# Kernel optimization log

Measured on AMD Instinct MI355X. Metric: run time of the kernel, lower is better.

Reference implementation:

```python
"""Hybrid streaming-encoder trunk: DEPTH post-norm (DeepNorm) layers, each with parallel head groups.

Each layer:
  u = h @ W_in  (one combined input projection, columns split into [pool group | ssm group])
  pool group (4 channel groups): trailing causal means over 2/4/8/16 frames minus the frame itself,
      per-group linear map, learned per-channel scale (PoolFormer style)
  ssm group (32 channel groups of 16): each group drives one 64-dim complex-diagonal state (S5 style,
      ZOH discretisation, associative scan over time), y = Re(C s) + D u, then GELU + GLU
  h = LayerNorm(alpha*h + concat(pool, ssm) @ W_out)
  r = alpha*h + SwiGLU(h)
  h = LayerNorm(r + sigmoid(r @ W_gate) * (p[i] @ W_ple))   (per-layer input embedding)

Inputs:  x (BATCH, SEQ, D_MODEL) float32, p (DEPTH, BATCH, SEQ, PLE_DIM) float32, per-layer stacked weights.
Output:  (BATCH, SEQ, D_MODEL).
"""
import math
import jax, jax.numpy as jnp
from jax import lax

D_MODEL = 1024
BATCH = 32
SEQ = 2048
DEPTH = 4

PLE_DIM = 256
MIX_WIDTH = D_MODEL
POOL_WIDTH = MIX_WIDTH // 2
SSM_WIDTH = MIX_WIDTH - POOL_WIDTH
POOL_WINDOWS = (2, 4, 8, 16)
POOL_GROUP = POOL_WIDTH // len(POOL_WINDOWS)
SSM_GROUP_CH = 16
SSM_GROUPS = SSM_WIDTH // SSM_GROUP_CH
SSM_STATE = 64
DT_MIN = 1e-3
DT_MAX = 1e-1
A_RE_MAX = -1e-4
_FF_RAW = -(-(8 * D_MODEL) // 3)
D_FF = -(-_FF_RAW // 256) * 256
DEEPNORM_ALPHA = (2.0 * DEPTH) ** 0.25
DEEPNORM_BETA = (8.0 * DEPTH) ** -0.25
LN_EPS = 1e-5


def layer_norm(x, g, b):
    xf = x.astype(jnp.float32)
    mu = jnp.mean(xf, axis=-1, keepdims=True)
    var = jnp.mean(jnp.square(xf - mu), axis=-1, keepdims=True)
    y = (xf - mu) * lax.rsqrt(var + LN_EPS) * g.astype(jnp.float32) + b.astype(jnp.float32)
    return y.astype(x.dtype)


def multiscale_pool(u, w, b, scale):
    """u: (B,S,POOL_WIDTH); w: (4,POOL_GROUP,POOL_GROUP); b, scale: (POOL_WIDTH,)."""
    bsz, s, _ = u.shape
    uf = u.astype(jnp.float32)
    pos = jnp.arange(1, s + 1, dtype=jnp.float32)[None, :, None]
    outs = []
    for g, win in enumerate(POOL_WINDOWS):
        ug = uf[..., g * POOL_GROUP:(g + 1) * POOL_GROUP]
        c = jnp.cumsum(ug, axis=1)
        lag = jnp.pad(c[:, :-win], ((0, 0), (win, 0), (0, 0)))
        mean = (c - lag) / jnp.minimum(pos, float(win))
        outs.append(mean - ug)
    z = jnp.stack(outs, axis=2)
    y = jnp.einsum('bsgc,gcd->bsgd', z, w.astype(jnp.float32)).reshape(bsz, s, POOL_WIDTH)
    return (y + b.astype(jnp.float32)) * scale.astype(jnp.float32)


def s5_mixer(u, a_re, a_im, log_dt, b_re, b_im, c_re, c_im, d, glu_w, glu_b):
    """u: (B,S,SSM_WIDTH). a_*: (G,N); log_dt: (G,); b_*: (G,N,16); c_*: (G,16,N); d: (SSM_WIDTH,)."""
    bsz, s, _ = u.shape
    f32 = jnp.float32
    uf = u.astype(f32)
    ug = uf.reshape(bsz, s, SSM_GROUPS, SSM_GROUP_CH)
    lam = lax.complex(jnp.minimum(a_re.astype(f32), A_RE_MAX), a_im.astype(f32))
    dt = jnp.exp(log_dt.astype(f32))[:, None]
    lam_bar = jnp.exp(lam * dt)
    b_mat = lax.complex(b_re.astype(f32), b_im.astype(f32))
    b_bar = ((lam_bar - 1.0) / lam)[..., None] * b_mat
    bu = lax.complex(jnp.einsum('bsgc,gnc->bsgn', ug, jnp.real(b_bar)),
                     jnp.einsum('bsgc,gnc->bsgn', ug, jnp.imag(b_bar)))
    a_seq = jnp.broadcast_to(lam_bar, (1, s) + lam_bar.shape)

    def combine(left, right):
        a_l, x_l = left
        a_r, x_r = right
        return a_r * a_l, a_r * x_l + x_r

    _, states = lax.associative_scan(combine, (a_seq, bu), axis=1)
    y = (jnp.einsum('bsgn,gcn->bsgc', jnp.real(states), c_re.astype(f32))
         - jnp.einsum('bsgn,gcn->bsgc', jnp.imag(states), c_im.astype(f32)))
    y = y.reshape(bsz, s, SSM_WIDTH) + d.astype(f32) * uf
    y = jax.nn.gelu(y)
    return y * jax.nn.sigmoid(y @ glu_w.astype(f32) + glu_b.astype(f32))


def setup_inputs(seed: int = 0) -> dict:
    key = jax.random.key(seed)
    ks = jax.random.split(key, 27)
    L, D, M, H = DEPTH, D_MODEL, MIX_WIDTH, D_FF
    G, N, C = SSM_GROUPS, SSM_STATE, SSM_GROUP_CH
    nrm = lambda k, shape, std: jax.random.normal(k, shape, jnp.float32) * std
    xavier = lambda fi, fo: math.sqrt(2.0 / (fi + fo))
    n_idx = jnp.arange(N, dtype=jnp.float32)
    return {
        "x": nrm(ks[0], (BATCH, SEQ, D), 1.0),
        "p": nrm(ks[1], (L, BATCH, SEQ, PLE_DIM), 1.0),
        "w_in": nrm(ks[2], (L, D, M), D ** -0.5),
        "pool_w": nrm(ks[3], (L, len(POOL_WINDOWS), POOL_GROUP, POOL_GROUP), POOL_GROUP ** -0.5),
        "pool_b": nrm(ks[4], (L, POOL_WIDTH), 0.01),
        "pool_scale": 1.0 + nrm(ks[5], (L, POOL_WIDTH), 0.02),
        "ssm_a_re": -0.5 + nrm(ks[6], (L, G, N), 0.01),
        "ssm_a_im": math.pi * n_idx[None, None, :] + nrm(ks[7], (L, G, N), 0.01),
        "ssm_log_dt": jax.random.uniform(ks[8], (L, G), jnp.float32, math.log(DT_MIN), math.log(DT_MAX)),
        "ssm_b_re": nrm(ks[9], (L, G, N, C), (2.0 * C) ** -0.5),
        "ssm_b_im": nrm(ks[10], (L, G, N, C), (2.0 * C) ** -0.5),
        "ssm_c_re": nrm(ks[11], (L, G, C, N), N ** -0.5),
        "ssm_c_im": nrm(ks[12], (L, G, C, N), N ** -0.5),
        "ssm_d": nrm(ks[13], (L, SSM_WIDTH), 1.0),
        "ssm_glu_w": nrm(ks[14], (L, SSM_WIDTH, SSM_WIDTH), SSM_WIDTH ** -0.5),
        "ssm_glu_b": nrm(ks[15], (L, SSM_WIDTH), 0.01),
        "w_out": nrm(ks[16], (L, M, D), xavier(M, D) * DEEPNORM_BETA),
        "ln1_g": 1.0 + nrm(ks[17], (L, D), 0.02),
        "ln1_b": nrm(ks[18], (L, D), 0.01),
        "ffn_w1": nrm(ks[19], (L, D, H), xavier(D, H)),
        "ffn_w3": nrm(ks[20], (L, D, H), xavier(D, H)),
        "ffn_w2": nrm(ks[21], (L, H, D), xavier(H, D) * DEEPNORM_BETA),
        "ple_w": nrm(ks[22], (L, PLE_DIM, D), xavier(PLE_DIM, D) * DEEPNORM_BETA),
        "ple_gate_w": nrm(ks[23], (L, D, D), D ** -0.5),
        "ln2_g": 1.0 + nrm(ks[24], (L, D), 0.02),
        "ln2_b": nrm(ks[25], (L, D), 0.01),
    }


def reference(x, p, w_in, pool_w, pool_b, pool_scale, ssm_a_re, ssm_a_im, ssm_log_dt,
              ssm_b_re, ssm_b_im, ssm_c_re, ssm_c_im, ssm_d, ssm_glu_w, ssm_glu_b,
              w_out, ln1_g, ln1_b, ffn_w1, ffn_w3, ffn_w2, ple_w, ple_gate_w, ln2_g, ln2_b):
    h = x
    for i in range(DEPTH):
        u = h @ w_in[i]
        y_pool = multiscale_pool(u[..., :POOL_WIDTH], pool_w[i], pool_b[i], pool_scale[i])
        y_ssm = s5_mixer(u[..., POOL_WIDTH:], ssm_a_re[i], ssm_a_im[i], ssm_log_dt[i],
                         ssm_b_re[i], ssm_b_im[i], ssm_c_re[i], ssm_c_im[i], ssm_d[i],
                         ssm_glu_w[i], ssm_glu_b[i])
        mix = jnp.concatenate([y_pool, y_ssm], axis=-1).astype(h.dtype) @ w_out[i]
        h = layer_norm(DEEPNORM_ALPHA * h + mix, ln1_g[i], ln1_b[i])
        f = (jax.nn.silu(h @ ffn_w1[i]) * (h @ ffn_w3[i])) @ ffn_w2[i]
        r = DEEPNORM_ALPHA * h + f
        e = (p[i] @ ple_w[i]) * jax.nn.sigmoid(r @ ple_gate_w[i])
        h = layer_norm(r + e, ln2_g[i], ln2_b[i])
    return h
```

## Files before the change

kernel.hip:

```cpp
#include <hip/hip_runtime.h>
#include <hip/hip_cooperative_groups.h>
#include <cstdio>
namespace cg = cooperative_groups;

#define LAS __attribute__((address_space(3)))
typedef unsigned short bf16_t;
typedef short bf16x8 __attribute__((ext_vector_type(8)));
typedef float f32x4 __attribute__((ext_vector_type(4)));
typedef float f32x2 __attribute__((ext_vector_type(2)));
typedef unsigned u32x4 __attribute__((ext_vector_type(4)));

constexpr int T_ = 65536, D_ = 1024, H_ = 2816, NL_ = 4, SEQ_ = 2048, PLE_ = 256;
constexpr float ALPHA = 1.6817928305074290f;
constexpr float LN_EPS = 1e-5f;
constexpr int LDS_BYTES = 144 * 1024;

constexpr size_t MiB = (size_t)1 << 20;
constexpr size_t WS_WIN = 0, WS_WOUT = 8 * MiB, WS_GATE = 16 * MiB, WS_GLU = 24 * MiB, WS_PLE = 26 * MiB, WS_W13 = 28 * MiB, WS_W2 = 72 * MiB,
                 WS_WCOMB = 94 * MiB, WS_CVEC = 102 * MiB, WS_STATS = 103 * MiB, WS_LBP = 107 * MiB, WS_BBAR = 112 * MiB, WS_KMAT = 113 * MiB,
                 WS_PG = 121 * MiB, WS_LOC = 153 * MiB, WS_BAUG = 169 * MiB, WS_X1 = 241 * MiB, WS_X2 = 369 * MiB, WS_PB = 497 * MiB, WS_BIG = 625 * MiB,
                 WS_STATS2 = 977 * MiB, WS_END = 993 * MiB;
constexpr size_t BIG_AAUG = 0, BIG_Q = 72 * MiB, BIG_YG = 136 * MiB, BIG_MIX = 200 * MiB, BIG_E = 0;
constexpr size_t WS_BAR = WS_CVEC + 768 * 1024;
constexpr int CVEC_PER_LAYER = 2 * 1024 + 2 * 5632;

struct Params { const float* in[26]; float* out; unsigned char* ws; };

__device__ __forceinline__ bf16_t f2bf(float f) { unsigned u = __float_as_uint(f); u += 0x7FFFu + ((u >> 16) & 1u); return (bf16_t)(u >> 16); }
__device__ __forceinline__ float bf2f(bf16_t b) { return __uint_as_float(((unsigned)b) << 16); }
__device__ __forceinline__ unsigned cvt_pk(float lo, float hi) { unsigned r; asm volatile("v_cvt_pk_bf16_f32 %0, %1, %2" : "=v"(r) : "v"(lo), "v"(hi)); return r; }
__device__ __forceinline__ float bflo(unsigned w) { return __uint_as_float(w << 16); }
__device__ __forceinline__ float bfhi(unsigned w) { return __uint_as_float(w & 0xffff0000u); }
__device__ __forceinline__ u32x4 pack8(const f32x4 a, const f32x4 b) { u32x4 w; w.x = cvt_pk(a[0], a[1]); w.y = cvt_pk(a[2], a[3]); w.z = cvt_pk(b[0], b[1]); w.w = cvt_pk(b[2], b[3]); return w; }
__device__ __forceinline__ void unpack8(const u32x4 w, f32x4& a, f32x4& b) { a = (f32x4){bflo(w.x), bfhi(w.x), bflo(w.y), bfhi(w.y)}; b = (f32x4){bflo(w.z), bfhi(w.z), bflo(w.w), bfhi(w.w)}; }
typedef unsigned u32x2 __attribute__((ext_vector_type(2)));
__device__ __forceinline__ void hl_store(bf16_t* X, signed char* LO, size_t off, const f32x4 va, const f32x4 vb) {
    const unsigned t0 = __float_as_uint(va[0]) + 0x8000u, t1 = __float_as_uint(va[1]) + 0x8000u, t2 = __float_as_uint(va[2]) + 0x8000u, t3 = __float_as_uint(va[3]) + 0x8000u;
    const unsigned t4 = __float_as_uint(vb[0]) + 0x8000u, t5 = __float_as_uint(vb[1]) + 0x8000u, t6 = __float_as_uint(vb[2]) + 0x8000u, t7 = __float_as_uint(vb[3]) + 0x8000u;
    u32x4 w; w.x = __builtin_amdgcn_perm(t1, t0, 0x07060302u); w.y = __builtin_amdgcn_perm(t3, t2, 0x07060302u); w.z = __builtin_amdgcn_perm(t5, t4, 0x07060302u); w.w = __builtin_amdgcn_perm(t7, t6, 0x07060302u);
    u32x2 l; l.x = __builtin_amdgcn_perm(t1, t0, 0x0c0c0501u) | __builtin_amdgcn_perm(t3, t2, 0x05010c0cu); l.y = __builtin_amdgcn_perm(t5, t4, 0x0c0c0501u) | __builtin_amdgcn_perm(t7, t6, 0x05010c0cu);
    *(u32x4*)(X + off) = w; *(u32x2*)(LO + off) = l;
}
__device__ __forceinline__ void hl_decode(const u32x4 w, const u32x2 l, f32x4& va, f32x4& vb) {
    va[0] = __uint_as_float(__builtin_amdgcn_perm(w.x, l.x, 0x0504000cu) - 0x7f80u); va[1] = __uint_as_float(__builtin_amdgcn_perm(w.x, l.x, 0x0706010cu) - 0x7f80u);
    va[2] = __uint_as_float(__builtin_amdgcn_perm(w.y, l.x, 0x0504020cu) - 0x7f80u); va[3] = __uint_as_float(__builtin_amdgcn_perm(w.y, l.x, 0x0706030cu) - 0x7f80u);
    vb[0] = __uint_as_float(__builtin_amdgcn_perm(w.z, l.y, 0x0504000cu) - 0x7f80u); vb[1] = __uint_as_float(__builtin_amdgcn_perm(w.z, l.y, 0x0706010cu) - 0x7f80u);
    vb[2] = __uint_as_float(__builtin_amdgcn_perm(w.w, l.y, 0x0504020cu) - 0x7f80u); vb[3] = __uint_as_float(__builtin_amdgcn_perm(w.w, l.y, 0x0706030cu) - 0x7f80u);
}
__device__ __forceinline__ void hl_load(const bf16_t* X, const signed char* LO, size_t off, f32x4& va, f32x4& vb) { hl_decode(*(const u32x4*)(X + off), *(const u32x2*)(LO + off), va, vb); }
__device__ __forceinline__ float sigmoidf_(float v) { return __builtin_amdgcn_rcpf(1.0f + __expf(-v)); }
__device__ __forceinline__ float gelu_tanh(float y) { const float z = 1.5957691216057308f * (y + 0.044715f * y * y * y); return y * sigmoidf_(z); }

#define XB_TMO      128
#define XB_XCNT(j)  (256  + 64 * (j))
#define XB_XSUB(j)  (1280 + 64 * (j))
#define XB_XGEN(j)  (2304 + 64 * (j))
#define XB_TOP      3328
#define XB_TOPGEN   3392
#define XCD_BAR_WORDS 3456
#define XB_SPIN_CAP (1u << 18)
__device__ __forceinline__ unsigned xb_ld(unsigned* p)              { return __hip_atomic_load(p, __ATOMIC_RELAXED, __HIP_MEMORY_SCOPE_AGENT); }
__device__ __forceinline__ unsigned xb_add(unsigned* p, unsigned v) { return __hip_atomic_fetch_add(p, v, __ATOMIC_RELAXED, __HIP_MEMORY_SCOPE_AGENT); }
__device__ __forceinline__ unsigned xb_xcc_id() { return (unsigned)__builtin_amdgcn_s_getreg((3 << 11) | 20) & 0xFu; }
#define XB_SPIN(cond, bar) do { unsigned _sp = 0; while (cond) { __builtin_amdgcn_s_sleep(1); \
    if ((++_sp & 255u) == 0u) { if (xb_ld(&(bar)[XB_TMO])) break; if (_sp > XB_SPIN_CAP) { atomicAdd(&(bar)[XB_TMO], 1u); break; } } } } while (0)
struct XcdBarrier { unsigned* bar; unsigned x; volatile LAS unsigned* st; };
__device__ __forceinline__ XcdBarrier xcd_barrier_post(unsigned* bar, volatile LAS unsigned* st) {
    XcdBarrier b; b.bar = bar; b.x = xb_xcc_id(); b.st = st;
    if (threadIdx.x == 0) (void)xb_add(&bar[XB_XCNT(b.x)], 1u);
    return b;
}
__device__ __forceinline__ void xcd_barrier_complete(unsigned* bar, unsigned x, unsigned& nloc, unsigned& nx) {
    const unsigned G = gridDim.x * gridDim.y * gridDim.z;
    unsigned sum, cnt, mine, sp = 0u;
    for (;;) {
        sum = 0u; cnt = 0u; mine = 0u;
#pragma unroll
        for (unsigned j = 0; j < 16; ++j) { const unsigned c = xb_ld(&bar[XB_XCNT(j)]); sum += c; cnt += (c > 0u) ? 1u : 0u; mine = (j == x) ? c : mine; }
        if (sum == G) break;
        __builtin_amdgcn_s_sleep(1);
        if ((++sp & 255u) == 0u) { if (xb_ld(&bar[XB_TMO])) break; if (sp > XB_SPIN_CAP) { atomicAdd(&bar[XB_TMO], 1u); break; } }
    }
    nloc = mine > 0u ? mine : 1u; nx = cnt > 0u ? cnt : 1u;
}
__device__ __forceinline__ void xcd_barrier(const XcdBarrier& b) {
    asm volatile("s_waitcnt vmcnt(0)" ::: "memory");
    __syncthreads();
    if (threadIdx.x == 0) {
        unsigned* bar = b.bar;
        __builtin_amdgcn_s_waitcnt(0);
        unsigned nloc = b.st[0], nx = b.st[1];
        if (nloc == 0u) { xcd_barrier_complete(bar, b.x, nloc, nx); b.st[0] = nloc; b.st[1] = nx; }
        const unsigned old = xb_add(&bar[XB_XSUB(b.x)], 1u);
        const unsigned gen = old / nloc;
        if (old + 1u == (gen + 1u) * nloc) {
            __builtin_amdgcn_fence(__ATOMIC_RELEASE, "agent");
            asm volatile("s_waitcnt vmcnt(0)" ::: "memory");
            const unsigned og = xb_add(&bar[XB_TOP], 1u);
            const unsigned tg = og / nx;
            if (og + 1u == (tg + 1u) * nx) xb_add(&bar[XB_TOPGEN], 1u);
            else XB_SPIN(xb_ld(&bar[XB_TOPGEN]) == tg, bar);
            __builtin_amdgcn_fence(__ATOMIC_ACQUIRE, "agent");
// ... 210 lines not shown
#pragma unroll
            for (int r = 0; r < 8; ++r) {
                if (r + 1 < 8) GLU_LOAD(r + 1, (r + 1) & 1);
                __builtin_amdgcn_sched_barrier(0);
                const int ai = r >> 2, m = r & 3, s = r & 1;
                BJLOOP { f32x4 ya, yb; unpack8(yw[s][bj], ya, yb);
                    f32x4 ga = acc[ai][bj][m][0] + ba[bj], gb = acc[ai][bj][m][1] + bb[bj];
#pragma unroll
                    for (int j = 0; j < 4; ++j) { ga[j] = ya[j] * sigmoidf_(ga[j]); gb[j] = yb[j] * sigmoidf_(gb[j]); }
                    acc[ai][bj][m][0] = ga; acc[ai][bj][m][1] = gb; }
                PIN(ai, m); asm volatile("" ::: "memory"); __builtin_amdgcn_sched_barrier(0);
            }
#undef GLU_LOAD
        }
        asm volatile("" : "+v"(fr), "+v"(fq) :: "memory");
        BJLOOP { const int c0 = COL_OF(u, bj);
            ROWLOOP { const int row = ROW_OF(u, ai, m); *(u32x4*)(MIX + (size_t)row * 1024 + 512 + c0) = pack8(acc[ai][bj][m][0], acc[ai][bj][m][1]); FENCE2; } }
    }
};
__device__ __forceinline__ void stats_publish(LAS unsigned char* red, float* st, const Acc& acc, const Unit& u, int wr, int wc, int fr, int fq) {
    LAS f32x2* R = (LAS f32x2*)red + wr * 512;
#pragma unroll
    for (int ai = 0; ai < 2; ++ai)
#pragma unroll
        for (int m = 0; m < 4; ++m) { float s = 0.f, ss = 0.f;
#pragma unroll
            for (int bj = 0; bj < 2; ++bj) { const f32x4 va = acc[ai][bj][m][0], vb = acc[ai][bj][m][1];
                s += (va[0] + va[1]) + (va[2] + va[3]) + (vb[0] + vb[1]) + (vb[2] + vb[3]);
                ss += (va[0] * va[0] + va[1] * va[1]) + (va[2] * va[2] + va[3] * va[3]) + (vb[0] * vb[0] + vb[1] * vb[1]) + (vb[2] * vb[2] + vb[3] * vb[3]); }
            s += __shfl_xor(s, 16); s += __shfl_xor(s, 32); ss += __shfl_xor(ss, 16); ss += __shfl_xor(ss, 32);
            if (fq == 0) R[((ai * 4 + m) * 16 + fr) * 4 + wc] = (f32x2){s, ss}; }
    asm volatile("s_waitcnt lgkmcnt(0)" ::: "memory"); __builtin_amdgcn_s_barrier(); asm volatile("" ::: "memory");
    const int lane = fq * 16 + fr;
    if (lane < 32) { const int rl = wc * 32 + lane; const f32x2 a = R[rl * 4], b = R[rl * 4 + 1], c = R[rl * 4 + 2], d = R[rl * 4 + 3];
        const int ai = rl >> 6, m = (rl >> 4) & 3, f = rl & 15; const int row = u.pm * BM + ai * HALF + wr * 64 + m * 16 + f;
        *(f32x2*)(st + ((size_t)row * 4 + u.pn) * 2) = (f32x2){(a.x + b.x) + (c.x + d.x), (a.y + b.y) + (c.y + d.y)}; }
}
template <bool STATS, bool SRC32>
struct EpiRes {
    const float* src32; const bf16_t* srcX; const float* st_in; const float* gam; const float* bet; int ln; bf16_t* X; signed char* LO; float* st_out; LAS unsigned char* red;
    __device__ __forceinline__ void operator()(Acc& acc, const Unit& u, int wr, int wc, int fr, int fq) const {
        ROW_STATS8(st_in, (!SRC32), mu8, rs8);
        f32x4 ga[2], gb[2], ba[2], bb[2];
        BJLOOP { const int c0 = COL_OF(u, bj);
            if (ln) { ga[bj] = *(const f32x4*)(gam + c0); gb[bj] = *(const f32x4*)(gam + c0 + 4); ba[bj] = *(const f32x4*)(bet + c0); bb[bj] = *(const f32x4*)(bet + c0 + 4); } }
        if (SRC32) {
        ROWLOOP { const int row = ROW_OF(u, ai, m); float mu, rstd; row_stats(st_in, row, ln, mu, rstd);
            BJLOOP { const size_t off = (size_t)row * 1024 + COL_OF(u, bj);
                f32x4 ha = *(const f32x4*)(src32 + off), hb = *(const f32x4*)(src32 + off + 4);
                if (ln) { ha = (ha - mu) * rstd * ga[bj] + ba[bj]; hb = (hb - mu) * rstd * gb[bj] + bb[bj]; }
                acc[ai][bj][m][0] += ALPHA * ha; acc[ai][bj][m][1] += ALPHA * hb; }
            PIN(ai, m); FENCE2; }
        } else {
            u32x4 hi[2][2]; u32x2 lo[2][2];
#define RES_LOAD(r, s) do { const int row_ = ROW_OF(u, (r) >> 2, (r) & 3); \
                BJLOOP { const size_t off_ = (size_t)row_ * 1024 + COL_OF(u, bj); hi[s][bj] = *(const u32x4*)(srcX + off_); lo[s][bj] = *(const u32x2*)(LO + off_); } } while (0)
            RES_LOAD(0, 0);
#pragma unroll
            for (int r = 0; r < 8; ++r) {
                if (r + 1 < 8) RES_LOAD(r + 1, (r + 1) & 1);
                __builtin_amdgcn_sched_barrier(0);
                const int ai = r >> 2, m = r & 3, s = r & 1;
                const float mu = mu8[r], rstd = rs8[r];
                BJLOOP { f32x4 ha, hb; hl_decode(hi[s][bj], lo[s][bj], ha, hb);
                    ha = (ha - mu) * rstd * ga[bj] + ba[bj]; hb = (hb - mu) * rstd * gb[bj] + bb[bj];
                    acc[ai][bj][m][0] += ALPHA * ha; acc[ai][bj][m][1] += ALPHA * hb; }
                PIN(ai, m); asm volatile("" ::: "memory"); __builtin_amdgcn_sched_barrier(0);
            }
#undef RES_LOAD
        }
        asm volatile("" : "+v"(fr), "+v"(fq) :: "memory");
        ROWLOOP { const int row = ROW_OF(u, ai, m);
            BJLOOP { const size_t off = (size_t)row * 1024 + COL_OF(u, bj); hl_store(X, LO, off, acc[ai][bj][m][0], acc[ai][bj][m][1]); }
            FENCE1; }
        if (STATS) stats_publish(red, st_out, acc, u, wr, wc, fr, fq);
    }
};
struct EpiFfn {
    const float* st; const float* c1; const float* c2; bf16_t* HID;
    __device__ __forceinline__ void operator()(Acc& acc, const Unit& u, int wr, int wc, int fr, int fq) const {
        const int r0 = u.pn * 256 + wc * 32 + 8 * fq, hc = u.pn * 128 + wc * 32 + 8 * fq;
        ROW_STATS8(st, true, mu8, rs8);
        const f32x4 g1a = *(const f32x4*)(c1 + r0), g1b = *(const f32x4*)(c1 + r0 + 4), g2a = *(const f32x4*)(c2 + r0), g2b = *(const f32x4*)(c2 + r0 + 4);
        const f32x4 u1a = *(const f32x4*)(c1 + r0 + 128), u1b = *(const f32x4*)(c1 + r0 + 132), u2a = *(const f32x4*)(c2 + r0 + 128), u2b = *(const f32x4*)(c2 + r0 + 132);
        ROWLOOP { const float mu = mu8[ai * 4 + m], rstd = rs8[ai * 4 + m];
            f32x4 ga = (acc[ai][0][m][0] - mu * g1a) * rstd + g2a, gb = (acc[ai][0][m][1] - mu * g1b) * rstd + g2b;
            const f32x4 ua = (acc[ai][1][m][0] - mu * u1a) * rstd + u2a, ub = (acc[ai][1][m][1] - mu * u1b) * rstd + u2b;
#pragma unroll
            for (int j = 0; j < 4; ++j) { ga[j] = ga[j] * sigmoidf_(ga[j]) * ua[j]; gb[j] = gb[j] * sigmoidf_(gb[j]) * ub[j]; }
            acc[ai][0][m][0] = ga; acc[ai][0][m][1] = gb; PIN(ai, m); FENCE2; }
        asm volatile("" : "+v"(fr), "+v"(fq) :: "memory");
        ROWLOOP { const int row = ROW_OF(u, ai, m); *(u32x4*)(HID + (size_t)row * H_ + hc) = pack8(acc[ai][0][m][0], acc[ai][0][m][1]); FENCE2; }
    }
};
struct EpiPle {
    bf16_t* E;
    __device__ __forceinline__ void operator()(Acc& acc, const Unit& u, int wr, int wc, int fr, int fq) const {
        ROWLOOP { const int row = ROW_OF(u, ai, m);
            BJLOOP *(u32x4*)(E + (size_t)row * 1024 + COL_OF(u, bj)) = pack8(acc[ai][bj][m][0], acc[ai][bj][m][1]);
            FENCE2; }
    }
};
struct EpiGate {
    const bf16_t* E; const bf16_t* Xr; bf16_t* X; signed char* LO; float* st_out; LAS unsigned char* red;
    __device__ __forceinline__ void operator()(Acc& acc, const Unit& u, int wr, int wc, int fr, int fq) const {
        {
            u32x4 hi[2][2], ee[2][2]; u32x2 lo[2][2];
#define GATE_LOAD(r, s) do { const int row_ = ROW_OF(u, (r) >> 2, (r) & 3); \
                BJLOOP { const size_t off_ = (size_t)row_ * 1024 + COL_OF(u, bj); hi[s][bj] = *(const u32x4*)(Xr + off_); lo[s][bj] = *(const u32x2*)(LO + off_); ee[s][bj] = *(const u32x4*)(E + off_); } } while (0)
            GATE_LOAD(0, 0);
#pragma unroll
            for (int r = 0; r < 8; ++r) {
                if (r + 1 < 8) GATE_LOAD(r + 1, (r + 1) & 1);
                __builtin_amdgcn_sched_barrier(0);
                const int ai = r >> 2, m = r & 3, s = r & 1;
                BJLOOP { f32x4 ra, rb; hl_decode(hi[s][bj], lo[s][bj], ra, rb); f32x4 ea, eb; unpack8(ee[s][bj], ea, eb);
                    f32x4 va, vb;
#pragma unroll
                    for (int j = 0; j < 4; ++j) { va[j] = ra[j] + ea[j] * sigmoidf_(acc[ai][bj][m][0][j]); vb[j] = rb[j] + eb[j] * sigmoidf_(acc[ai][bj][m][1][j]); }
                    acc[ai][bj][m][0] = va; acc[ai][bj][m][1] = vb; }
                PIN(ai, m); asm volatile("" ::: "memory"); __builtin_amdgcn_sched_barrier(0);
            }
#undef GATE_LOAD
        }
        asm volatile("" : "+v"(fr), "+v"(fq) :: "memory");
        ROWLOOP { const int row = ROW_OF(u, ai, m);
            BJLOOP { const size_t off = (size_t)row * 1024 + COL_OF(u, bj); hl_store(X, LO, off, acc[ai][bj][m][0], acc[ai][bj][m][1]); }
            FENCE1; }
        stats_publish(red, st_out, acc, u, wr, wc, fr, fq);
    }
};

__device__ void transpose_job(float* tile  , const float* src, int lds_, int K, int N, const float* scale, bf16_t* dst, int mode, int off, int& base,
                              const float* bet = nullptr, float* c1 = nullptr, float* c2 = nullptr, int coff = 0) {
    const int tid = threadIdx.x, G = gridDim.x, nkt = K / 64, nnt = N / 64, ntile = nkt * nnt;
    int first = ((int)blockIdx.x - base) % G; if (first < 0) first += G;
    for (int t = first; t < ntile; t += G) {
        const int kt = t / nnt, ntl = t % nnt;
        __syncthreads();
#pragma unroll
        for (int pss = 0; pss < 2; ++pss) { const int kk = pss * 32 + (tid >> 4), n4 = (tid & 15) * 4;
            const f32x4 v = *(const f32x4*)(src + (size_t)(kt * 64 + kk) * lds_ + ntl * 64 + n4);
            tile[(n4 + 0) * 65 + kk] = v[0]; tile[(n4 + 1) * 65 + kk] = v[1]; tile[(n4 + 2) * 65 + kk] = v[2]; tile[(n4 + 3) * 65 + kk] = v[3]; }
        __syncthreads();
        { const int n = tid >> 3, k8 = (tid & 7) * 8; const float* r = tile + n * 65 + k8;
            float sc[8];
#pragma unroll
            for (int j = 0; j < 8; ++j) sc[j] = scale ? scale[kt * 64 + k8 + j] : 1.0f;
            u32x4 w; w.x = cvt_pk(r[0] * sc[0], r[1] * sc[1]); w.y = cvt_pk(r[2] * sc[2], r[3] * sc[3]); w.z = cvt_pk(r[4] * sc[4], r[5] * sc[5]); w.w = cvt_pk(r[6] * sc[6], r[7] * sc[7]);
            const int ng = ntl * 64 + n; const int drow = mode ? ((ng >> 7) * 256 + (ng & 127) + off) : ng;
            *(u32x4*)(dst + (size_t)drow * K + kt * 64 + k8) = w;
            if (c1) {
                float s1 = (bflo(w.x) + bfhi(w.x)) + (bflo(w.y) + bfhi(w.y)) + (bflo(w.z) + bfhi(w.z)) + (bflo(w.w) + bfhi(w.w)), s2 = 0.f;
#pragma unroll
                for (int j = 0; j < 8; ++j) s2 += r[j] * bet[kt * 64 + k8 + j];
                s1 += __shfl_xor(s1, 1); s1 += __shfl_xor(s1, 2); s1 += __shfl_xor(s1, 4); s2 += __shfl_xor(s2, 1); s2 += __shfl_xor(s2, 2); s2 += __shfl_xor(s2, 4);
                if ((tid & 7) == 0) { atomicAdd(c1 + coff + drow, s1); atomicAdd(c2 + coff + drow, s2); } }
        }
    }
    base = (base + ntile) % G;
}

template <int W>
__device__ __forceinline__ void fir_item(const bf16_t* __restrict__ qb, bf16_t* __restrict__ mb, int t0, const f32x4 ba, const f32x4 bb, const f32x4 sa, const f32x4 sb) {
    constexpr int TS = 8, NR = W - 1 + TS;
    u32x4 raw[NR];
#pragma unroll
    for (int r = 0; r < NR; ++r) { const int t = t0 - (W - 1) + r; raw[r] = (t >= 0) ? *(const u32x4*)(qb + (size_t)t * 512) : (u32x4){0u, 0u, 0u, 0u}; }
    f32x4 sma = {0.f, 0.f, 0.f, 0.f}, smb = sma;
#pragma unroll
    for (int r = 0; r < W - 1; ++r) { f32x4 a, c; unpack8(raw[r], a, c); sma += a; smb += c; }
#pragma unroll
    for (int j = 0; j < TS; ++j) { const int t = t0 + j; f32x4 a, c; unpack8(raw[W - 1 + j], a, c); sma += a; smb += c;
        const float inv = 1.0f / (float)((t + 1) < W ? (t + 1) : W);
        *(u32x4*)(mb + (size_t)t * 1024) = pack8((sma * inv - a + ba) * sa, (smb * inv - c + bb) * sb);
        f32x4 a2, c2; unpack8(raw[j], a2, c2); sma -= a2; smb -= c2; }
}
__device__ __forceinline__ int bx_() { int b = blockIdx.x; asm volatile("" : "+s"(b)); return b; }
__global__ void __launch_bounds__(512, 2) fwd_megakernel(Params p) {
    extern __shared__ __attribute__((aligned(16))) unsigned char lds_raw[];
    LAS unsigned char* lds = (LAS unsigned char*)lds_raw;
    cg::grid_group grid = cg::this_grid();
    const int G = gridDim.x;
    { volatile LAS unsigned* xst = (volatile LAS unsigned*)(lds + 136 * 1024); if (threadIdx.x == 0) { xst[0] = 0u; xst[1] = 0u; } __syncthreads(); (void)xcd_barrier_post((unsigned*)(p.ws + WS_BAR), xst); }
#define GRID_BAR() do { XcdBarrier xb_; xb_.bar = (unsigned*)(p.ws + WS_BAR); xb_.x = xb_xcc_id(); xb_.st = (volatile LAS unsigned*)(lds + 136 * 1024); xcd_barrier(xb_); } while (0)
#define FRESH_TID() int tid = threadIdx.x; asm volatile("" : "+v"(tid)); const size_t gtid = (size_t)blockIdx.x * 512 + tid, gsz = (size_t)G * 512; (void)gsz; (void)gtid;
    unsigned char* ws = p.ws;
    const float* x = p.in[0]; const float* pin = p.in[1];
    bf16_t* X1 = (bf16_t*)(ws + WS_X1); bf16_t* X2 = (bf16_t*)(ws + WS_X2); bf16_t* PB = (bf16_t*)p.out;
    signed char* LO = (signed char*)(ws + WS_PB);
    float* STATS = (float*)(ws + WS_STATS2); float* LBP = (float*)(ws + WS_LBP); float* BBAR = (float*)(ws + WS_BBAR); float* KMAT = (float*)(ws + WS_KMAT);
    bf16_t* PG = (bf16_t*)(ws + WS_PG); float* LOC = (float*)(ws + WS_LOC); bf16_t* BAUG = (bf16_t*)(ws + WS_BAUG);
    float* WCOMB = (float*)(ws + WS_WCOMB); float* CVEC = (float*)(ws + WS_CVEC);
    bf16_t* AAUG = (bf16_t*)(ws + WS_BIG + BIG_AAUG); bf16_t* Q = (bf16_t*)(ws + WS_BIG + BIG_Q); bf16_t* YG = (bf16_t*)(ws + WS_BIG + BIG_YG);
    bf16_t* MIX = (bf16_t*)(ws + WS_BIG + BIG_MIX); bf16_t* HID = (bf16_t*)(ws + WS_BIG); bf16_t* EB = (bf16_t*)((unsigned char*)p.out + 128 * MiB);

    { FRESH_TID();
    for (size_t i = gtid; i < (size_t)NL_ * CVEC_PER_LAYER; i += gsz) CVEC[i] = 0.f;
    for (size_t i = gtid; i < (size_t)T_ * D_ / 8; i += gsz) { const f32x4 a = ((const f32x4*)x)[2 * i], b = ((const f32x4*)x)[2 * i + 1]; ((u32x4*)X1)[i] = pack8(a, b); }
    for (size_t i = gtid; i < (size_t)NL_ * T_ * PLE_ / 8; i += gsz) { const f32x4 a = ((const f32x4*)pin)[2 * i], b = ((const f32x4*)pin)[2 * i + 1]; ((u32x4*)PB)[i] = pack8(a, b); }
    for (size_t it = gtid; it < (size_t)NL_ * 32 * 64 * 66; it += gsz) {
        const int i = (int)(it / 66), k = (int)(it % 66), lg = i >> 6;
        const double ar = fmin((double)p.in[6][i], -1e-4), aim = (double)p.in[7][i], dt = exp((double)p.in[8][lg]);
        if (k <= 64) { const double mag = exp(ar * dt * k), ang = aim * dt * k; LBP[((size_t)i * 65 + k) * 2] = (float)(mag * cos(ang)); LBP[((size_t)i * 65 + k) * 2 + 1] = (float)(mag * sin(ang)); }
        else { const double mag = exp(ar * dt), ang = aim * dt; const double nr = mag * cos(ang) - 1.0, ni = mag * sin(ang), den = ar * ar + aim * aim;
            const double qr = (nr * ar + ni * aim) / den, qi = (ni * ar - nr * aim) / den;
            for (int c = 0; c < 16; ++c) { const double br = (double)p.in[9][(size_t)i * 16 + c], bi = (double)p.in[10][(size_t)i * 16 + c];
                BBAR[((size_t)i * 16 + c) * 2] = (float)(qr * br - qi * bi); BBAR[((size_t)i * 16 + c) * 2 + 1] = (float)(qr * bi + qi * br); } }
    }
    for (size_t i = gtid; i < (size_t)NL_ * 1024 * 512; i += gsz) {
        const int d = (int)(i & 127), gp = (int)((i >> 7) & 3), k = (int)((i >> 9) & 1023), l = (int)(i >> 19);
        const float* wi = p.in[2] + ((size_t)l * 1024 + k) * 1024 + gp * 128; const float* wp = p.in[3] + ((size_t)(l * 4 + gp) * 128) * 128 + d;
        float s = 0.f;
        for (int c = 0; c < 128; ++c) s += wi[c] * wp[(size_t)c * 128];
        WCOMB[i] = s;
    }
    }
    if (gridDim.x == 0x7fffffffu) grid.sync();
    GRID_BAR();

    { FRESH_TID();
    for (size_t i = gtid; i < (size_t)NL_ * 32 * 64 * 16; i += gsz) {
        const int c = (int)(i & 15), lag = (int)((i >> 4) & 63), lg = (int)(i >> 10);
        const float* cre = p.in[11] + ((size_t)lg * 16 + c) * 64; const float* cim = p.in[12] + ((size_t)lg * 16 + c) * 64;
        f32x4 s0 = {0.f, 0.f, 0.f, 0.f}, s1 = s0, s2 = s0, s3 = s0;
        for (int n = 0; n < 64; ++n) { const size_t sn = (size_t)lg * 64 + n; const f32x2 pw = *(const f32x2*)(LBP + (sn * 65 + lag) * 2);
            const float er = cre[n] * pw.x - cim[n] * pw.y, ei = cre[n] * pw.y + cim[n] * pw.x;
            const f32x4* bb = (const f32x4*)(BBAR + sn * 32);
#pragma unroll
            for (int q = 0; q < 8; ++q) { const f32x4 b = bb[q]; const float v0 = er * b[0] - ei * b[1], v1 = er * b[2] - ei * b[3];
                if (q < 2) { s0[(q & 1) * 2] += v0; s0[(q & 1) * 2 + 1] += v1; } else if (q < 4) { s1[(q & 1) * 2] += v0; s1[(q & 1) * 2 + 1] += v1; }
                else if (q < 6) { s2[(q & 1) * 2] += v0; s2[(q & 1) * 2 + 1] += v1; } else { s3[(q & 1) * 2] += v0; s3[(q & 1) * 2 + 1] += v1; } } }
        f32x4* dst = (f32x4*)(KMAT + i * 16); dst[0] = s0; dst[1] = s1; dst[2] = s2; dst[3] = s3;
    }
    for (size_t i = gtid; i < (size_t)NL_ * 32 * 128 * 128; i += gsz) {
        const int v = (int)(i & 127), nri = (int)((i >> 7) & 127), lg = (int)(i >> 14); const int sl = v >> 1, c0 = (v & 1) * 8, n = nri >> 1, ri = nri & 1;
        const size_t sn = (size_t)lg * 64 + n; const float pr = LBP[(sn * 65 + (63 - sl)) * 2], pi = LBP[(sn * 65 + (63 - sl)) * 2 + 1];
        float o[8];
#pragma unroll
        for (int j = 0; j < 8; ++j) { const float br = BBAR[(sn * 16 + c0 + j) * 2], bi = BBAR[(sn * 16 + c0 + j) * 2 + 1]; o[j] = ri ? (pr * bi + pi * br) : (pr * br - pi * bi); }
        u32x4 w; w.x = cvt_pk(o[0], o[1]); w.y = cvt_pk(o[2], o[3]); w.z = cvt_pk(o[4], o[5]); w.w = cvt_pk(o[6], o[7]);
        *(u32x4*)(PG + ((size_t)lg * 128 + nri) * 1024 + sl * 16 + c0) = w;
    }
    {
        float* tile = (float*)lds_raw; int base = 0;
        for (int l = 0; l < NL_; ++l) {
            const float* g2p = l ? p.in[24] + (size_t)(l - 1) * 1024 : nullptr; const float* g1 = p.in[17] + (size_t)l * 1024;
            bf16_t* WIN = (bf16_t*)(ws + WS_WIN) + (size_t)l * 1024 * 1024;
// ... 39 lines not shown
                      const float nr = ar * sr - ai_ * si + lc[j].x, ni = ar * si + ai_ * sr + lc[j].y; sr = nr; si = ni; }
              }
          }
        }
        {
            FRESH_TID();
            for (size_t it = gtid; it < (size_t)32 * 256 * 64; it += gsz) {
                const int c16 = (int)(it & 15), tch = (int)((it >> 4) & 255), grp = (int)((it >> 12) & 3), b = (int)(it >> 14); const int cvv = grp * 16 + c16, t0 = tch * 8;
                const bf16_t* qb = Q + (size_t)b * SEQ_ * 512 + cvv * 8; bf16_t* mb = MIX + (size_t)b * SEQ_ * 1024 + cvv * 8;
                const float* pb = p.in[4] + (size_t)l * 512 + cvv * 8; const float* ps = p.in[5] + (size_t)l * 512 + cvv * 8;
                const f32x4 ba = *(const f32x4*)pb, bb = *(const f32x4*)(pb + 4), sa = *(const f32x4*)ps, sb = *(const f32x4*)(ps + 4);
                if (grp == 0) fir_item<2>(qb, mb, t0, ba, bb, sa, sb); else if (grp == 1) fir_item<4>(qb, mb, t0, ba, bb, sa, sb);
                else if (grp == 2) fir_item<8>(qb, mb, t0, ba, bb, sa, sb); else fir_item<16>(qb, mb, t0, ba, bb, sa, sb);
            }
        }
        const int nsw = G, swi = (int)blockIdx.x;
        { FRESH_TID();
        const float* kmat_l = KMAT + (size_t)l * 32 * 64 * 256;
        for (size_t i0 = gtid; i0 < (size_t)32 * 1024 * 128; i0 += 4 * gsz) {
            f32x4 a[4], b[4]; bool nz[4];
#pragma unroll
            for (int j = 0; j < 4; ++j) { const size_t i = i0 + j * gsz; const int kv = (int)(i & 127), rowi = (int)((i >> 7) & 1023), gg = (int)(i >> 17); const int tl = rowi >> 4, c = rowi & 15, sl = kv >> 1, c0 = (kv & 1) * 8;
                nz[j] = (i < (size_t)32 * 1024 * 128) && (sl <= tl);
                if (nz[j]) { const float* km = kmat_l + ((((size_t)gg * 64 + (tl - sl)) * 16 + c) * 16 + c0); a[j] = *(const f32x4*)km; b[j] = *(const f32x4*)(km + 4); }
                else { a[j] = (f32x4){0.f, 0.f, 0.f, 0.f}; b[j] = a[j]; } }
#pragma unroll
            for (int j = 0; j < 4; ++j) { const size_t i = i0 + j * gsz; if (i < (size_t)32 * 1024 * 128) { const int kv = (int)(i & 127); const size_t grow = i >> 7;
                *(u32x4*)(BAUG + grow * 1152 + kv * 8) = pack8(a[j], b[j]); } }
        }
        for (size_t i = gtid; i < (size_t)32 * 1024 * 16; i += gsz) {
            const int kv = (int)(i & 15), rowi = (int)((i >> 4) & 1023), gg = (int)(i >> 14); const int tl = rowi >> 4, c = rowi & 15, n0 = kv * 4; const size_t lg = (size_t)l * 32 + gg;
            const f32x4 cr = *(const f32x4*)(p.in[11] + (lg * 16 + c) * 64 + n0), ci = *(const f32x4*)(p.in[12] + (lg * 16 + c) * 64 + n0);
            float o[8];
#pragma unroll
            for (int j = 0; j < 4; ++j) { const f32x2 pw = *(const f32x2*)(LBP + ((lg * 64 + n0 + j) * 65 + tl + 1) * 2); o[2 * j] = cr[j] * pw.x - ci[j] * pw.y; o[2 * j + 1] = -(cr[j] * pw.y + ci[j] * pw.x); }
            u32x4 w; w.x = cvt_pk(o[0], o[1]); w.y = cvt_pk(o[2], o[3]); w.z = cvt_pk(o[4], o[5]); w.w = cvt_pk(o[6], o[7]);
            *(u32x4*)(BAUG + ((size_t)gg * 1024 + rowi) * 1152 + 1024 + kv * 8) = w;
        }
        }
        GRID_BAR();
        { Gemm g{AAUG, BAUG, 1152, 1152, 1152, (size_t)1024 * 1152 * 2, (size_t)1024 * 1152 * 2, 0}; Sched S; S.init(1024, 1024, 32, G, bx_());
          EpiSsm E{AAUG, p.in[13] + (size_t)l * 512, YG}; gemm_phase(lds, g, S, E); }
        GRID_BAR();
        { Gemm g{YG, (const bf16_t*)(ws + WS_GLU) + (size_t)l * 512 * 512, 512, 512, 512, 0, 0, 0}; Sched S; S.init(T_, 512, 1, G, bx_());
          EpiGlu E{YG, p.in[15] + (size_t)l * 512, MIX}; gemm_phase(lds, g, S, E); }
        GRID_BAR();
        { Gemm g{MIX, (const bf16_t*)(ws + WS_WOUT) + (size_t)l * 1024 * 1024, 1024, 1024, 1024, 0, 0, 0}; Sched S; S.init(T_, 1024, 1, G, bx_());
          if (l == 0) { EpiRes<true, true> E{x, nullptr, st2p, x, x, 0, X1, LO, st1, lds + 128 * 1024}; gemm_phase(lds, g, S, E); }
          else { EpiRes<true, false> E{nullptr, X1, st2p, p.in[24] + (size_t)(l - 1) * 1024, p.in[25] + (size_t)(l - 1) * 1024, 1, X1, LO, st1, lds + 128 * 1024}; gemm_phase(lds, g, S, E); } }
        GRID_BAR();
        { Gemm g{X1, (const bf16_t*)(ws + WS_W13) + (size_t)l * 5632 * 1024, 1024, 1024, 1024, 0, 0, 0}; Sched S; S.init(T_, 5632, 1, G, bx_());
          EpiFfn E{st1, cv + 2048, cv + 2048 + 5632, HID}; gemm_phase(lds, g, S, E); }
        GRID_BAR();
        { const int ple_first = (bx_() >> 3) & 1;
          for (int step = 0; step < 2; ++step) {
            if ((step == 0) == (ple_first != 0)) {
              Gemm g{PB + (size_t)l * T_ * PLE_, (const bf16_t*)(ws + WS_PLE) + (size_t)l * 1024 * 256, 256, 256, 256, 0, 0, 0}; Sched S; S.init(T_, 1024, 1, G, bx_());
              EpiPle E{EB}; gemm_phase(lds, g, S, E);
            } else {
              Gemm g{HID, (const bf16_t*)(ws + WS_W2) + (size_t)l * 1024 * H_, H_, H_, H_, 0, 0, 0}; Sched S; S.init(T_, 1024, 1, G, bx_());
              EpiRes<false, false> E{nullptr, X1, st1, p.in[17] + (size_t)l * 1024, p.in[18] + (size_t)l * 1024, 1, X2, LO, nullptr, lds + 128 * 1024}; gemm_phase(lds, g, S, E);
            }
          } }
        GRID_BAR();
        { Gemm g{X2, (const bf16_t*)(ws + WS_GATE) + (size_t)l * 1024 * 1024, 1024, 1024, 1024, 0, 0, 0}; Sched S; S.init(T_, 1024, 1, G, bx_());
          EpiGate E{EB, X2, X1, LO, st2, lds + 128 * 1024}; gemm_phase(lds, g, S, E); }
        GRID_BAR();
    }
    {
        FRESH_TID();
        const float* st = STATS + (size_t)(2 * NL_ - 1) * T_ * 8; const float* gam = p.in[24] + (size_t)(NL_ - 1) * 1024; const float* bet = p.in[25] + (size_t)(NL_ - 1) * 1024;
        for (size_t i = gtid; i < (size_t)T_ * D_ / 8; i += gsz) { const int row = (int)(i >> 7), c = (int)(i & 127) * 8; float mu, rstd; row_stats(st, row, true, mu, rstd);
            f32x4 va, vb; hl_load(X1, LO, i * 8, va, vb);
            ((f32x4*)p.out)[2 * i] = (va - mu) * rstd * *(const f32x4*)(gam + c) + *(const f32x4*)(bet + c);
            ((f32x4*)p.out)[2 * i + 1] = (vb - mu) * rstd * *(const f32x4*)(gam + c + 4) + *(const f32x4*)(bet + c + 4); }
    }
}

extern "C" void kernel_launch(void* const* d_in, const int* in_sizes, int n_in, void* d_out, int out_size, void* d_ws, size_t ws_size, hipStream_t stream) {
    static int grid = 0;
    if (!grid) {
        int dev = 0, cus = 0, per_cu = 0;
        (void)hipGetDevice(&dev);
        (void)hipDeviceGetAttribute(&cus, hipDeviceAttributeMultiprocessorCount, dev);
        if (hipFuncSetAttribute((const void*)fwd_megakernel, hipFuncAttributeMaxDynamicSharedMemorySize, LDS_BYTES) != hipSuccess) fprintf(stderr, "hipFuncSetAttribute failed\n");
        (void)hipOccupancyMaxActiveBlocksPerMultiprocessor(&per_cu, (const void*)fwd_megakernel, 512, LDS_BYTES);
        if (per_cu < 1) fprintf(stderr, "occupancy query says %d blocks per CU\n", per_cu);
        if (ws_size < WS_END || n_in != 26 || out_size != T_ * D_) fprintf(stderr, "unexpected sizes: ws %zu n_in %d out %d\n", ws_size, n_in, out_size);
        grid = cus > 0 ? cus : 256;
    }
    if (hipMemsetAsync((unsigned char*)d_ws + WS_BAR, 0, XCD_BAR_WORDS * 4, stream) != hipSuccess) fprintf(stderr, "memset of the barrier words failed\n");
    Params p{};
    for (int i = 0; i < 26; ++i) p.in[i] = (const float*)d_in[i];
    p.out = (float*)d_out; p.ws = (unsigned char*)d_ws;
    void* args[] = {&p};
    hipError_t e = hipLaunchCooperativeKernel((const void*)fwd_megakernel, dim3(grid), dim3(512), args, LDS_BYTES, stream);
    if (e != hipSuccess) fprintf(stderr, "cooperative launch failed: %s (grid %d)\n", hipGetErrorString(e), grid);
}
```

Baseline: 8.984 ms.

## Interleave low-byte residual layout per lane and reorder PLE GEMM after W2

Changes the LO residual byte array to a lane-blocked layout so each thread reads and writes one 16-byte vector instead of two 8-byte accesses per row. The final output pass is updated to read the new layout. Separately, it moves the EB buffer from the output region into the workspace. It also runs the W2 GEMM first and the PLE GEMM afterwards, with no grid barrier between the PLE GEMM and the gate GEMM. That ordering relies on each block reading back only the EB tiles it wrote itself, and it removes one grid-wide barrier per layer.

```diff
diff --git a/kernel.hip b/kernel.hip
--- a/kernel.hip
+++ b/kernel.hip
@@ -34,20 +34,21 @@
 __device__ __forceinline__ u32x4 pack8(const f32x4 a, const f32x4 b) { u32x4 w; w.x = cvt_pk(a[0], a[1]); w.y = cvt_pk(a[2], a[3]); w.z = cvt_pk(b[0], b[1]); w.w = cvt_pk(b[2], b[3]); return w; }
 __device__ __forceinline__ void unpack8(const u32x4 w, f32x4& a, f32x4& b) { a = (f32x4){bflo(w.x), bfhi(w.x), bflo(w.y), bfhi(w.y)}; b = (f32x4){bflo(w.z), bfhi(w.z), bflo(w.w), bfhi(w.w)}; }
 typedef unsigned u32x2 __attribute__((ext_vector_type(2)));
-__device__ __forceinline__ void hl_store(bf16_t* X, signed char* LO, size_t off, const f32x4 va, const f32x4 vb) {
+__device__ __forceinline__ void hl_pack(const f32x4 va, const f32x4 vb, u32x4& w, u32x2& l) {
     const unsigned t0 = __float_as_uint(va[0]) + 0x8000u, t1 = __float_as_uint(va[1]) + 0x8000u, t2 = __float_as_uint(va[2]) + 0x8000u, t3 = __float_as_uint(va[3]) + 0x8000u;
     const unsigned t4 = __float_as_uint(vb[0]) + 0x8000u, t5 = __float_as_uint(vb[1]) + 0x8000u, t6 = __float_as_uint(vb[2]) + 0x8000u, t7 = __float_as_uint(vb[3]) + 0x8000u;
-    u32x4 w; w.x = __builtin_amdgcn_perm(t1, t0, 0x07060302u); w.y = __builtin_amdgcn_perm(t3, t2, 0x07060302u); w.z = __builtin_amdgcn_perm(t5, t4, 0x07060302u); w.w = __builtin_amdgcn_perm(t7, t6, 0x07060302u);
-    u32x2 l; l.x = __builtin_amdgcn_perm(t1, t0, 0x0c0c0501u) | __builtin_amdgcn_perm(t3, t2, 0x05010c0cu); l.y = __builtin_amdgcn_perm(t5, t4, 0x0c0c0501u) | __builtin_amdgcn_perm(t7, t6, 0x05010c0cu);
-    *(u32x4*)(X + off) = w; *(u32x2*)(LO + off) = l;
-}
+    w.x = __builtin_amdgcn_perm(t1, t0, 0x07060302u); w.y = __builtin_amdgcn_perm(t3, t2, 0x07060302u); w.z = __builtin_amdgcn_perm(t5, t4, 0x07060302u); w.w = __builtin_amdgcn_perm(t7, t6, 0x07060302u);
+    l.x = __builtin_amdgcn_perm(t1, t0, 0x0c0c0501u) | __builtin_amdgcn_perm(t3, t2, 0x05010c0cu); l.y = __builtin_amdgcn_perm(t5, t4, 0x0c0c0501u) | __builtin_amdgcn_perm(t7, t6, 0x05010c0cu);
+}
+__device__ __forceinline__ size_t lo_off(int row, int pn, int wc, int fq) { return ((((size_t)row * 4 + pn) * 4 + wc) * 4 + fq) * 16; }
 __device__ __forceinline__ void hl_decode(const u32x4 w, const u32x2 l, f32x4& va, f32x4& vb) {
     va[0] = __uint_as_float(__builtin_amdgcn_perm(w.x, l.x, 0x0504000cu) - 0x7f80u); va[1] = __uint_as_float(__builtin_amdgcn_perm(w.x, l.x, 0x0706010cu) - 0x7f80u);
     va[2] = __uint_as_float(__builtin_amdgcn_perm(w.y, l.x, 0x0504020cu) - 0x7f80u); va[3] = __uint_as_float(__builtin_amdgcn_perm(w.y, l.x, 0x0706030cu) - 0x7f80u);
     vb[0] = __uint_as_float(__builtin_amdgcn_perm(w.z, l.y, 0x0504000cu) - 0x7f80u); vb[1] = __uint_as_float(__builtin_amdgcn_perm(w.z, l.y, 0x0706010cu) - 0x7f80u);
     vb[2] = __uint_as_float(__builtin_amdgcn_perm(w.w, l.y, 0x0504020cu) - 0x7f80u); vb[3] = __uint_as_float(__builtin_amdgcn_perm(w.w, l.y, 0x0706030cu) - 0x7f80u);
 }
-__device__ __forceinline__ void hl_load(const bf16_t* X, const signed char* LO, size_t off, f32x4& va, f32x4& vb) { hl_decode(*(const u32x4*)(X + off), *(const u32x2*)(LO + off), va, vb); }
+__device__ __forceinline__ void hl_load(const bf16_t* X, const signed char* LO, int row, int col, f32x4& va, f32x4& vb) { const int c = col & 255;
+    hl_decode(*(const u32x4*)(X + (size_t)row * 1024 + col), *(const u32x2*)(LO + lo_off(row, col >> 8, (c >> 5) & 3, (c >> 3) & 3) + (c >> 7) * 8), va, vb); }
 __device__ __forceinline__ float sigmoidf_(float v) { return __builtin_amdgcn_rcpf(1.0f + __expf(-v)); }
 __device__ __forceinline__ float gelu_tanh(float y) { const float z = 1.5957691216057308f * (y + 0.044715f * y * y * y); return y * sigmoidf_(z); }
 
@@ -364,9 +365,9 @@
                 acc[ai][bj][m][0] += ALPHA * ha; acc[ai][bj][m][1] += ALPHA * hb; }
             PIN(ai, m); FENCE2; }
         } else {
-            u32x4 hi[2][2]; u32x2 lo[2][2];
+            u32x4 hi[2][2], lo4[2];
 #define RES_LOAD(r, s) do { const int row_ = ROW_OF(u, (r) >> 2, (r) & 3); \
-                BJLOOP { const size_t off_ = (size_t)row_ * 1024 + COL_OF(u, bj); hi[s][bj] = *(const u32x4*)(srcX + off_); lo[s][bj] = *(const u32x2*)(LO + off_); } } while (0)
+                lo4[s] = *(const u32x4*)(LO + lo_off(row_, u.pn, wc, fq)); BJLOOP { const size_t off_ = (size_t)row_ * 1024 + COL_OF(u, bj); hi[s][bj] = *(const u32x4*)(srcX + off_); } } while (0)
             RES_LOAD(0, 0);
 #pragma unroll
             for (int r = 0; r < 8; ++r) {
@@ -374,7 +375,7 @@
                 __builtin_amdgcn_sched_barrier(0);
                 const int ai = r >> 2, m = r & 3, s = r & 1;
                 const float mu = mu8[r], rstd = rs8[r];
-                BJLOOP { f32x4 ha, hb; hl_decode(hi[s][bj], lo[s][bj], ha, hb);
+                BJLOOP { f32x4 ha, hb; hl_decode(hi[s][bj], bj ? (u32x2){lo4[s].z, lo4[s].w} : (u32x2){lo4[s].x, lo4[s].y}, ha, hb);
                     ha = (ha - mu) * rstd * ga[bj] + ba[bj]; hb = (hb - mu) * rstd * gb[bj] + bb[bj];
                     acc[ai][bj][m][0] += ALPHA * ha; acc[ai][bj][m][1] += ALPHA * hb; }
                 PIN(ai, m); asm volatile("" ::: "memory"); __builtin_amdgcn_sched_barrier(0);
@@ -383,7 +384,8 @@
         }
         asm volatile("" : "+v"(fr), "+v"(fq) :: "memory");
         ROWLOOP { const int row = ROW_OF(u, ai, m);
-            BJLOOP { const size_t off = (size_t)row * 1024 + COL_OF(u, bj); hl_store(X, LO, off, acc[ai][bj][m][0], acc[ai][bj][m][1]); }
+            { u32x4 w0, w1; u32x2 l0, l1; hl_pack(acc[ai][0][m][0], acc[ai][0][m][1], w0, l0); hl_pack(acc[ai][1][m][0], acc[ai][1][m][1], w1, l1);
+              *(u32x4*)(X + (size_t)row * 1024 + COL_OF(u, 0)) = w0; *(u32x4*)(X + (size_t)row * 1024 + COL_OF(u, 1)) = w1; *(u32x4*)(LO + lo_off(row, u.pn, wc, fq)) = (u32x4){l0.x, l0.y, l1.x, l1.y}; }
             FENCE1; }
         if (STATS) stats_publish(red, st_out, acc, u, wr, wc, fr, fq);
     }
@@ -417,16 +419,16 @@
     const bf16_t* E; const bf16_t* Xr; bf16_t* X; signed char* LO; float* st_out; LAS unsigned char* red;
     __device__ __forceinline__ void operator()(Acc& acc, const Unit& u, int wr, int wc, int fr, int fq) const {
         {
-            u32x4 hi[2][2], ee[2][2]; u32x2 lo[2][2];
+            u32x4 hi[2][2], ee[2][2], lo4[2];
 #define GATE_LOAD(r, s) do { const int row_ = ROW_OF(u, (r) >> 2, (r) & 3); \
-                BJLOOP { const size_t off_ = (size_t)row_ * 1024 + COL_OF(u, bj); hi[s][bj] = *(const u32x4*)(Xr + off_); lo[s][bj] = *(const u32x2*)(LO + off_); ee[s][bj] = *(const u32x4*)(E + off_); } } while (0)
+                lo4[s] = *(const u32x4*)(LO + lo_off(row_, u.pn, wc, fq)); BJLOOP { const size_t off_ = (size_t)row_ * 1024 + COL_OF(u, bj); hi[s][bj] = *(const u32x4*)(Xr + off_); ee[s][bj] = *(const u32x4*)(E + off_); } } while (0)
             GATE_LOAD(0, 0);
 #pragma unroll
             for (int r = 0; r < 8; ++r) {
                 if (r + 1 < 8) GATE_LOAD(r + 1, (r + 1) & 1);
                 __builtin_amdgcn_sched_barrier(0);
                 const int ai = r >> 2, m = r & 3, s = r & 1;
-                BJLOOP { f32x4 ra, rb; hl_decode(hi[s][bj], lo[s][bj], ra, rb); f32x4 ea, eb; unpack8(ee[s][bj], ea, eb);
+                BJLOOP { f32x4 ra, rb; hl_decode(hi[s][bj], bj ? (u32x2){lo4[s].z, lo4[s].w} : (u32x2){lo4[s].x, lo4[s].y}, ra, rb); f32x4 ea, eb; unpack8(ee[s][bj], ea, eb);
                     f32x4 va, vb;
 #pragma unroll
                     for (int j = 0; j < 4; ++j) { va[j] = ra[j] + ea[j] * sigmoidf_(acc[ai][bj][m][0][j]); vb[j] = rb[j] + eb[j] * sigmoidf_(acc[ai][bj][m][1][j]); }
@@ -437,7 +439,8 @@
         }
         asm volatile("" : "+v"(fr), "+v"(fq) :: "memory");
         ROWLOOP { const int row = ROW_OF(u, ai, m);
-            BJLOOP { const size_t off = (size_t)row * 1024 + COL_OF(u, bj); hl_store(X, LO, off, acc[ai][bj][m][0], acc[ai][bj][m][1]); }
+            { u32x4 w0, w1; u32x2 l0, l1; hl_pack(acc[ai][0][m][0], acc[ai][0][m][1], w0, l0); hl_pack(acc[ai][1][m][0], acc[ai][1][m][1], w1, l1);
+              *(u32x4*)(X + (size_t)row * 1024 + COL_OF(u, 0)) = w0; *(u32x4*)(X + (size_t)row * 1024 + COL_OF(u, 1)) = w1; *(u32x4*)(LO + lo_off(row, u.pn, wc, fq)) = (u32x4){l0.x, l0.y, l1.x, l1.y}; }
             FENCE1; }
         stats_publish(red, st_out, acc, u, wr, wc, fr, fq);
     }
@@ -505,7 +508,7 @@
     bf16_t* PG = (bf16_t*)(ws + WS_PG); float* LOC = (float*)(ws + WS_LOC); bf16_t* BAUG = (bf16_t*)(ws + WS_BAUG);
     float* WCOMB = (float*)(ws + WS_WCOMB); float* CVEC = (float*)(ws + WS_CVEC);
     bf16_t* AAUG = (bf16_t*)(ws + WS_BIG + BIG_AAUG); bf16_t* Q = (bf16_t*)(ws + WS_BIG + BIG_Q); bf16_t* YG = (bf16_t*)(ws + WS_BIG + BIG_YG);
-    bf16_t* MIX = (bf16_t*)(ws + WS_BIG + BIG_MIX); bf16_t* HID = (bf16_t*)(ws + WS_BIG); bf16_t* EB = (bf16_t*)((unsigned char*)p.out + 128 * MiB);
+    bf16_t* MIX = (bf16_t*)(ws + WS_BIG + BIG_MIX); bf16_t* HID = (bf16_t*)(ws + WS_BIG); bf16_t* EB = (bf16_t*)(ws + WS_BIG + BIG_E);
 
     { FRESH_TID();
     for (size_t i = gtid; i < (size_t)NL_ * CVEC_PER_LAYER; i += gsz) CVEC[i] = 0.f;
@@ -651,17 +654,11 @@
         { Gemm g{X1, (const bf16_t*)(ws + WS_W13) + (size_t)l * 5632 * 1024, 1024, 1024, 1024, 0, 0, 0}; Sched S; S.init(T_, 5632, 1, G, bx_());
           EpiFfn E{st1, cv + 2048, cv + 2048 + 5632, HID}; gemm_phase(lds, g, S, E); }
         GRID_BAR();
-        { const int ple_first = (bx_() >> 3) & 1;
-          for (int step = 0; step < 2; ++step) {
-            if ((step == 0) == (ple_first != 0)) {
-              Gemm g{PB + (size_t)l * T_ * PLE_, (const bf16_t*)(ws + WS_PLE) + (size_t)l * 1024 * 256, 256, 256, 256, 0, 0, 0}; Sched S; S.init(T_, 1024, 1, G, bx_());
-              EpiPle E{EB}; gemm_phase(lds, g, S, E);
-            } else {
-              Gemm g{HID, (const bf16_t*)(ws + WS_W2) + (size_t)l * 1024 * H_, H_, H_, H_, 0, 0, 0}; Sched S; S.init(T_, 1024, 1, G, bx_());
-              EpiRes<false, false> E{nullptr, X1, st1, p.in[17] + (size_t)l * 1024, p.in[18] + (size_t)l * 1024, 1, X2, LO, nullptr, lds + 128 * 1024}; gemm_phase(lds, g, S, E);
-            }
-          } }
-        GRID_BAR();
+        { Gemm g{HID, (const bf16_t*)(ws + WS_W2) + (size_t)l * 1024 * H_, H_, H_, H_, 0, 0, 0}; Sched S; S.init(T_, 1024, 1, G, bx_());
+          EpiRes<false, false> E{nullptr, X1, st1, p.in[17] + (size_t)l * 1024, p.in[18] + (size_t)l * 1024, 1, X2, LO, nullptr, lds + 128 * 1024}; gemm_phase(lds, g, S, E); }
+        GRID_BAR();
+        { Gemm g{PB + (size_t)l * T_ * PLE_, (const bf16_t*)(ws + WS_PLE) + (size_t)l * 1024 * 256, 256, 256, 256, 0, 0, 0}; Sched S; S.init(T_, 1024, 1, G, bx_());
+          EpiPle E{EB}; gemm_phase(lds, g, S, E); }
         { Gemm g{X2, (const bf16_t*)(ws + WS_GATE) + (size_t)l * 1024 * 1024, 1024, 1024, 1024, 0, 0, 0}; Sched S; S.init(T_, 1024, 1, G, bx_());
           EpiGate E{EB, X2, X1, LO, st2, lds + 128 * 1024}; gemm_phase(lds, g, S, E); }
         GRID_BAR();
@@ -670,7 +667,7 @@
         FRESH_TID();
         const float* st = STATS + (size_t)(2 * NL_ - 1) * T_ * 8; const float* gam = p.in[24] + (size_t)(NL_ - 1) * 1024; const float* bet = p.in[25] + (size_t)(NL_ - 1) * 1024;
         for (size_t i = gtid; i < (size_t)T_ * D_ / 8; i += gsz) { const int row = (int)(i >> 7), c = (int)(i & 127) * 8; float mu, rstd; row_stats(st, row, true, mu, rstd);
-            f32x4 va, vb; hl_load(X1, LO, i * 8, va, vb);
+            f32x4 va, vb; hl_load(X1, LO, row, c, va, vb);
             ((f32x4*)p.out)[2 * i] = (va - mu) * rstd * *(const f32x4*)(gam + c) + *(const f32x4*)(bet + c);
             ((f32x4*)p.out)[2 * i + 1] = (vb - mu) * rstd * *(const f32x4*)(gam + c + 4) + *(const f32x4*)(bet + c + 4); }
     }
```

Measured after the change: 8.803 ms. 1.02x faster.
